# Performance work log

Hardware: AMD Instinct MI355X
Metric: run time of the kernel (lower is better)

Reference implementation:

```python
"""Hybrid streaming-encoder residual block (DEPTH layers, pre-RMSNorm, parallel gated branches).

Each layer: h = RMSNorm(x); one combined input projection of h feeds three parallel branches
  A: chunked softmax attention (8 heads x 128) over a 9-chunk key band (own chunk + 8 previous),
     per-head QK-RMSNorm, learned per-head bias indexed by clipped relative distance;
  B: RWKV-7 time mixing (16 heads x 64): token-shift lerp, data-dependent decay, in-context
     learning rate, vector-valued delta-rule state update, per-head GroupNorm and bonus term;
  C: cross-attention (4 heads x 256) into 256 RMS-normalised memory tokens, QK-RMSNorm.
Every branch output is multiplied by a SiLU gate path of its own width (from the combined
projection), projected to D_MODEL, merged with per-channel sigmoid gates computed from h
(one gate per branch), then one output projection and the residual add.

Inputs: x (BATCH, SEQ, D_MODEL), mem (BATCH, N_MEM, D_MODEL), per-layer weights stacked on a
leading DEPTH axis. Output: (BATCH, SEQ, D_MODEL).
"""
import numpy as np
import jax
import jax.numpy as jnp
from jax import lax

D_MODEL = 2048
BATCH = 8
SEQ = 2048
DEPTH = 1

CHUNK = 64
N_MEM = 256
NORM_EPS = 1e-6
NEG_INF = -1e30

A_HEADS = 8
A_HEAD_DIM = 128
A_WIDTH = A_HEADS * A_HEAD_DIM
A_LEFT_CHUNKS = 8
A_BAND = (A_LEFT_CHUNKS + 1) * CHUNK
REL_CLIP = 128

B_HEADS = 16
B_HEAD_DIM = 64
B_WIDTH = B_HEADS * B_HEAD_DIM
DECAY_LORA = 64
ICLR_LORA = 64
GN_EPS = 64e-5

C_HEADS = 4
C_HEAD_DIM = 256
C_WIDTH = C_HEADS * C_HEAD_DIM

IN_SPLITS = (A_WIDTH,) * 4 + (B_WIDTH,) * 4 + (DECAY_LORA, ICLR_LORA) + (C_WIDTH,) * 2 + (D_MODEL,) * 3
IN_COLS = sum(IN_SPLITS)


def rms_norm(x, g):
    xf = x.astype(jnp.float32)
    y = xf * lax.rsqrt(jnp.mean(xf * xf, axis=-1, keepdims=True) + NORM_EPS)
    return (y * g.astype(jnp.float32)).astype(x.dtype)


def _rel_index():
    r = np.arange(CHUNK)[:, None]
    m = np.arange(A_BAND)[None, :]
    dist = r + A_LEFT_CHUNKS * CHUNK - m
    return np.clip(dist, -REL_CLIP, REL_CLIP) + REL_CLIP


def chunked_band_attention(q, k, v, rel_bias):
    bsz, s, h, dh = q.shape
    n_chunks = s // CHUNK
    pad = A_LEFT_CHUNKS * CHUNK
    kp = jnp.pad(k, ((0, 0), (pad, 0), (0, 0), (0, 0)))
    vp = jnp.pad(v, ((0, 0), (pad, 0), (0, 0), (0, 0)))
    bias = rel_bias[:, _rel_index()].astype(jnp.float32)
    band_pos = jnp.arange(A_BAND) - pad
    scale = dh ** -0.5

    def one_chunk(c):
        start = c * CHUNK
        qc = lax.dynamic_slice_in_dim(q, start, CHUNK, axis=1)
        kc = lax.dynamic_slice_in_dim(kp, start, A_BAND, axis=1)
        vc = lax.dynamic_slice_in_dim(vp, start, A_BAND, axis=1)
        sc = jnp.einsum('bqhd,bkhd->bhqk', qc, kc, preferred_element_type=jnp.float32) * scale + bias
        valid = (start + band_pos) >= 0
        sc = jnp.where(valid[None, None, None, :], sc, NEG_INF)
        p = jax.nn.softmax(sc, axis=-1)
        return jnp.einsum('bhqk,bkhd->bqhd', p.astype(vc.dtype), vc)

    out = lax.map(one_chunk, jnp.arange(n_chunks))
    return jnp.transpose(out, (1, 0, 2, 3, 4)).reshape(bsz, s, h * dh)


def token_shift_lerp(p, mu):
    prev = jnp.pad(p, ((0, 0), (1, 0), (0, 0)))[:, :-1]
    return p + mu * (prev - p)


def rwkv7_scan(r, decay, k, v, a_vec, b_vec):
    bsz, _, h, n = r.shape

    def step(state, inp):
        r_t, w_t, k_t, v_t, a_t, b_t = inp
        sa = jnp.einsum('bhij,bhj->bhi', state, a_t)
        state = state * w_t[:, :, None, :] + sa[..., None] * b_t[:, :, None, :] + v_t[..., None] * k_t[:, :, None, :]
        return state, jnp.einsum('bhij,bhj->bhi', state, r_t)

    xs = tuple(jnp.moveaxis(t, 1, 0) for t in (r, decay, k, v, a_vec, b_vec))
    s0 = jnp.zeros((bsz, h, n, n), jnp.float32)
    _, out = lax.scan(step, s0, xs)
    return jnp.moveaxis(out, 0, 1)


def rwkv7_time_mix(p_r, p_k, p_v, p_wd, p_ad, mu_rkv, mu_w, mu_a, w0, w2, a0, a2, k_k, k_a, r_k, ln_w, ln_b):
    f = lambda t: t.astype(jnp.float32)
    p_r, p_k, p_v, p_wd, p_ad = f(p_r), f(p_k), f(p_v), f(p_wd), f(p_ad)
    bsz, s, _ = p_r.shape
    r = token_shift_lerp(p_r, f(mu_rkv[0]))
    k = token_shift_lerp(p_k, f(mu_rkv[1]))
    v = token_shift_lerp(p_v, f(mu_rkv[2]))
    wd = token_shift_lerp(p_wd, f(mu_w))
    ad = token_shift_lerp(p_ad, f(mu_a))
    w = -jax.nn.softplus(-(f(w0) + jnp.tanh(wd) @ f(w2))) - 0.5
    decay = jnp.exp(-jnp.exp(w))
    a = jax.nn.sigmoid(f(a0) + ad @ f(a2))
    heads = lambda t: t.reshape(bsz, s, B_HEADS, B_HEAD_DIM)
    kk = heads(k * f(k_k))
    kk = kk * lax.rsqrt(jnp.maximum(jnp.sum(kk * kk, axis=-1, keepdims=True), 1e-24))
    k = k * (1.0 + (a - 1.0) * f(k_a))
    rh, kh, vh, ah, dh = heads(r), heads(k), heads(v), heads(a), heads(decay)
    o = rwkv7_scan(rh, dh, kh, vh, -kk, kk * ah)
    mean = jnp.mean(o, axis=-1, keepdims=True)
    var = jnp.mean(jnp.square(o - mean), axis=-1, keepdims=True)
    o = ((o - mean) * lax.rsqrt(var + GN_EPS)).reshape(bsz, s, B_WIDTH) * f(ln_w) + f(ln_b)
    bonus = jnp.sum(rh * kh * f(r_k), axis=-1, keepdims=True) * vh
    return o + bonus.reshape(bsz, s, B_WIDTH)


def memory_cross_attention(q, mk, mv):
    bsz, s, h, dh = q.shape
    sc = jnp.einsum('bshd,bmhd->bhsm', q, mk, preferred_element_type=jnp.float32) * (dh ** -0.5)
    p = jax.nn.softmax(sc, axis=-1)
    out = jnp.einsum('bhsm,bmhd->bshd', p.astype(mv.dtype), mv)
    return out.reshape(bsz, s, h * dh)


def hybrid_layer(x, mem, norm_g, w_in, a_q_g, a_k_g, a_rel_bias, w_up_a,
                 b_mu_rkv, b_mu_w, b_mu_a, b_w0, b_w2, b_a0, b_a2, b_k_k, b_k_a, b_r_k,
                 b_ln_w, b_ln_b, w_up_b, mem_norm_g, w_mem_kv, c_q_g, c_k_g, w_up_c, w_o):
    bsz, s, _ = x.shape
    h = rms_norm(x, norm_g)
    proj = h @ w_in
    offsets = np.cumsum(np.array(IN_SPLITS))[:-1].tolist()
    (aq, ak, av, az, br, bk, bv, bz, bwd, bad, cq, cz, ga, gb, gc) = jnp.split(proj, offsets, axis=-1)

    aq = rms_norm(aq.reshape(bsz, s, A_HEADS, A_HEAD_DIM), a_q_g)
    ak = rms_norm(ak.reshape(bsz, s, A_HEADS, A_HEAD_DIM), a_k_g)
    av = av.reshape(bsz, s, A_HEADS, A_HEAD_DIM)
    ya = chunked_band_attention(aq, ak, av, a_rel_bias) * jax.nn.silu(az)

    yb = rwkv7_time_mix(br, bk, bv, bwd, bad, b_mu_rkv, b_mu_w, b_mu_a, b_w0, b_w2, b_a0, b_a2,
                        b_k_k, b_k_a, b_r_k, b_ln_w, b_ln_b).astype(x.dtype) * jax.nn.silu(bz)

    m = rms_norm(mem, mem_norm_g)
    mk, mv = jnp.split(m @ w_mem_kv, 2, axis=-1)
    mk = rms_norm(mk.reshape(bsz, N_MEM, C_HEADS, C_HEAD_DIM), c_k_g)
    mv = mv.reshape(bsz, N_MEM, C_HEADS, C_HEAD_DIM)
    cq = rms_norm(cq.reshape(bsz, s, C_HEADS, C_HEAD_DIM), c_q_g)
    yc = memory_cross_attention(cq, mk, mv) * jax.nn.silu(cz)

    merged = (jax.nn.sigmoid(ga) * (ya @ w_up_a)
              + jax.nn.sigmoid(gb) * (yb @ w_up_b)
              + jax.nn.sigmoid(gc) * (yc @ w_up_c))
    return x + merged @ w_o


def setup_inputs(seed: int = 0) -> dict:
    key = jax.random.key(seed)
    ks = jax.random.split(key, 32)
    nrm = lambda k, shape, sc: jax.random.normal(k, shape, jnp.float32) * sc
    L = DEPTH
    return {
        "x": nrm(ks[0], (BATCH, SEQ, D_MODEL), 1.0),
        "mem": nrm(ks[1], (BATCH, N_MEM, D_MODEL), 1.0),
        "norm_g": 1.0 + nrm(ks[2], (L, D_MODEL), 0.1),
        "w_in": nrm(ks[3], (L, D_MODEL, IN_COLS), D_MODEL ** -0.5),
        "a_q_g": 1.0 + nrm(ks[4], (L, A_HEAD_DIM), 0.1),
        "a_k_g": 1.0 + nrm(ks[5], (L, A_HEAD_DIM), 0.1),
        "a_rel_bias": nrm(ks[6], (L, A_HEADS, 2 * REL_CLIP + 1), 0.5),
        "w_up_a": nrm(ks[7], (L, A_WIDTH, D_MODEL), A_WIDTH ** -0.5),
        "b_mu_rkv": jax.random.uniform(ks[8], (L, 3, B_WIDTH), jnp.float32),
        "b_mu_w": jax.random.uniform(ks[9], (L, DECAY_LORA), jnp.float32),
        "b_mu_a": jax.random.uniform(ks[10], (L, ICLR_LORA), jnp.float32),
        "b_w0": jax.random.uniform(ks[11], (L, B_WIDTH), jnp.float32, minval=-3.0, maxval=0.5),
        "b_w2": nrm(ks[12], (L, DECAY_LORA, B_WIDTH), 0.1),
        "b_a0": nrm(ks[13], (L, B_WIDTH), 0.5),
        "b_a2": nrm(ks[14], (L, ICLR_LORA, B_WIDTH), 0.1),
        "b_k_k": 0.85 + nrm(ks[15], (L, B_WIDTH), 0.05),
        "b_k_a": 1.0 + nrm(ks[16], (L, B_WIDTH), 0.05),
        "b_r_k": nrm(ks[17], (L, B_HEADS, B_HEAD_DIM), 0.1),
        "b_ln_w": 1.0 + nrm(ks[18], (L, B_WIDTH), 0.1),
        "b_ln_b": nrm(ks[19], (L, B_WIDTH), 0.02),
        "w_up_b": nrm(ks[20], (L, B_WIDTH, D_MODEL), B_WIDTH ** -0.5),
        "mem_norm_g": 1.0 + nrm(ks[21], (L, D_MODEL), 0.1),
        "w_mem_kv": nrm(ks[22], (L, D_MODEL, 2 * C_WIDTH), D_MODEL ** -0.5),
        "c_q_g": 1.0 + nrm(ks[23], (L, C_HEAD_DIM), 0.1),
        "c_k_g": 1.0 + nrm(ks[24], (L, C_HEAD_DIM), 0.1),
        "w_up_c": nrm(ks[25], (L, C_WIDTH, D_MODEL), C_WIDTH ** -0.5),
        "w_o": nrm(ks[26], (L, D_MODEL, D_MODEL), D_MODEL ** -0.5),
    }


def reference(x, mem, norm_g, w_in, a_q_g, a_k_g, a_rel_bias, w_up_a,
              b_mu_rkv, b_mu_w, b_mu_a, b_w0, b_w2, b_a0, b_a2, b_k_k, b_k_a, b_r_k,
              b_ln_w, b_ln_b, w_up_b, mem_norm_g, w_mem_kv, c_q_g, c_k_g, w_up_c, w_o):
    for l in range(DEPTH):
        x = hybrid_layer(x, mem, norm_g[l], w_in[l], a_q_g[l], a_k_g[l], a_rel_bias[l], w_up_a[l],
                         b_mu_rkv[l], b_mu_w[l], b_mu_a[l], b_w0[l], b_w2[l], b_a0[l], b_a2[l],
                         b_k_k[l], b_k_a[l], b_r_k[l], b_ln_w[l], b_ln_b[l], w_up_b[l],
                         mem_norm_g[l], w_mem_kv[l], c_q_g[l], c_k_g[l], w_up_c[l], w_o[l])
    return x
```

## Files before the change

kernel.hip:

```cpp
#include <hip/hip_runtime.h>
#include <hip/hip_cooperative_groups.h>
#include <cstdio>
namespace cg = cooperative_groups;

#define DI __device__ __forceinline__
#define LAS __attribute__((address_space(3)))
typedef unsigned short bf16_t;
typedef short bf16x8 __attribute__((ext_vector_type(8)));
typedef float f32x2 __attribute__((ext_vector_type(2)));
typedef float f32x4 __attribute__((ext_vector_type(4)));
typedef float f32x16 __attribute__((ext_vector_type(16)));
typedef unsigned u32x2 __attribute__((ext_vector_type(2)));
typedef unsigned u32x4 __attribute__((ext_vector_type(4)));
typedef __bf16 bf16v2 __attribute__((ext_vector_type(2)));

constexpr int T_TOK = 16384, DM = 2048, SEQ = 2048, NB = 8, NMEM = 256;
constexpr int INC = 16512;
constexpr int NTHREADS = 512;
constexpr int LDS_BYTES = 139264;

constexpr size_t SZ_WT = (size_t)INC * DM * 2;
constexpr size_t OFF_WT = 0;
constexpr size_t OFF_WMEM = OFF_WT + SZ_WT;
constexpr size_t OFF_WUA = OFF_WMEM + (size_t)2048 * 2048 * 2;
constexpr size_t OFF_WUB = OFF_WUA + (size_t)2048 * 1024 * 2;
constexpr size_t OFF_WUC = OFF_WUB + (size_t)2048 * 1024 * 2;
constexpr size_t OFF_WO = OFF_WUC + (size_t)2048 * 1024 * 2;
constexpr size_t OFF_H = OFF_WO + (size_t)2048 * 2048 * 2;
constexpr size_t OFF_M = OFF_H + (size_t)T_TOK * 2048 * 2;
constexpr size_t OFF_PA = OFF_M + (size_t)2048 * 2048 * 2;
constexpr size_t OFF_PB = OFF_PA + (size_t)T_TOK * 3072 * 2;
constexpr size_t OFF_PL = OFF_PB + (size_t)T_TOK * 4096 * 2;
constexpr size_t OFF_PC = OFF_PL + (size_t)T_TOK * 256 * 2;
constexpr size_t OFF_VT = OFF_PC + (size_t)T_TOK * 2048 * 2;
constexpr size_t OFF_MK = OFF_VT + (size_t)1024 * T_TOK * 2;
constexpr size_t OFF_MVT = OFF_MK + (size_t)2048 * 1024 * 2;
constexpr size_t OFF_CTR = OFF_MVT + (size_t)1024 * 2048 * 2;
constexpr size_t WS_END = OFF_CTR + 256;
constexpr size_t OFF_MERGED = OFF_PB;
constexpr size_t OFF_SCR = OFF_PB + (size_t)T_TOK * 2048 * 2;
constexpr size_t OFF_G = OFF_PA;
constexpr size_t SCR_PER_WG = 2 * 131072;
constexpr size_t OFF_YA = 0, OFF_YB = (size_t)T_TOK * 1024 * 2, OFF_YC = 2 * OFF_YB;
constexpr size_t OFF_G2 = 3 * OFF_YB;

struct Params {
    const float* in[27];
    float* out;
    unsigned char* ws;
    int G; int pad;
};
enum { I_X = 0, I_MEM, I_NORMG, I_WIN, I_AQG, I_AKG, I_RELB, I_WUPA, I_MURKV, I_MUW, I_MUA, I_W0, I_W2, I_A0, I_A2, I_KK, I_KA, I_RK, I_LNW, I_LNB, I_WUPB,
       I_MEMG, I_WMEMKV, I_CQG, I_CKG, I_WUPC, I_WO };

DI unsigned pack2(float lo, float hi) { f32x2 v = {lo, hi}; bf16v2 b = __builtin_convertvector(v, bf16v2); return __builtin_bit_cast(unsigned, b); }
DI float bflo(unsigned u) { return __uint_as_float(u << 16); }
DI float bfhi(unsigned u) { return __uint_as_float(u & 0xffff0000u); }
DI float sigmoidf_(float x) { return __builtin_amdgcn_rcpf(1.0f + __expf(-x)); }
DI float siluf_(float x) { return x * sigmoidf_(x); }
DI float wave_sum(float v) {
#pragma unroll
    for (int o = 32; o > 0; o >>= 1) v += __shfl_xor(v, o);
    return v;
}
template <int CTRL> DI float dpp_mov(float x) { return __int_as_float(__builtin_amdgcn_update_dpp(0, __float_as_int(x), CTRL, 0xf, 0xf, false)); }
DI float reduce8(float x) {
    x += dpp_mov<0xB1>(x);
    x += dpp_mov<0x4E>(x);
    x += dpp_mov<0x141>(x);
    return x;
}
DI int crow(int i, int h) { return (i & 3) + 8 * (i >> 2) + 4 * h; }
#define MFMA32(a, b, c) __builtin_amdgcn_mfma_f32_32x32x16_bf16((a), (b), (c), 0, 0, 0)

struct TrTile { const float* src; bf16_t* dst; int R, C, tr, tc; };
DI void tr_load(const TrTile& t, f32x4& v0, f32x4& v1, int tid) {
    const int r = tid >> 3, cs = (tid & 7) * 8;
    const float* sp = t.src + (size_t)(t.tr * 64 + r) * t.C + t.tc * 64 + cs;
    v0 = __builtin_nontemporal_load((const f32x4*)sp); v1 = __builtin_nontemporal_load((const f32x4*)(sp + 4));
}
DI void tr_to_lds(const f32x4& v0, const f32x4& v1, float* lds, int tid) {
    const int r = tid >> 3, cs = (tid & 7) * 8;
    float* lp = lds + r * 65 + cs;
    lp[0] = v0[0]; lp[1] = v0[1]; lp[2] = v0[2]; lp[3] = v0[3]; lp[4] = v1[0]; lp[5] = v1[1]; lp[6] = v1[2]; lp[7] = v1[3];
}
DI void tr_store(const TrTile& t, const float* lds, int tid) {
    const int c = tid >> 3, ks = (tid & 7) * 8;
    u32x4 o;
    o[0] = pack2(lds[(ks + 0) * 65 + c], lds[(ks + 1) * 65 + c]);
    o[1] = pack2(lds[(ks + 2) * 65 + c], lds[(ks + 3) * 65 + c]);
    o[2] = pack2(lds[(ks + 4) * 65 + c], lds[(ks + 5) * 65 + c]);
    o[3] = pack2(lds[(ks + 6) * 65 + c], lds[(ks + 7) * 65 + c]);
    *(u32x4*)(t.dst + (size_t)(t.tc * 64 + c) * t.R + t.tr * 64 + ks) = o;
}
DI void rms_load(f32x4 (&v)[8], const float* __restrict__ x, int lane) {
#pragma unroll
    for (int i = 0; i < 8; ++i) v[i] = __builtin_nontemporal_load((const f32x4*)x + i * 64 + lane);
}
DI void rms_finish(const f32x4 (&v)[8], const float* __restrict__ g, bf16_t* __restrict__ out, int lane) {
    float ss = 0.f;
#pragma unroll
    for (int i = 0; i < 8; ++i) ss += v[i][0] * v[i][0] + v[i][1] * v[i][1] + v[i][2] * v[i][2] + v[i][3] * v[i][3];
    ss = wave_sum(ss);
    const float rstd = rsqrtf(ss * (1.0f / 2048.0f) + 1e-6f);
#pragma unroll
    for (int i = 0; i < 8; ++i) {
        const f32x4 g4 = ((const f32x4*)g)[i * 64 + lane];
        u32x2 o; o[0] = pack2(v[i][0] * rstd * g4[0], v[i][1] * rstd * g4[1]); o[1] = pack2(v[i][2] * rstd * g4[2], v[i][3] * rstd * g4[3]);
        ((u32x2*)out)[i * 64 + lane] = o;
    }
}
DI void phase0(const Params& p, unsigned char* smem) {
    float* lds = (float*)smem;
    const int G = p.G, c = blockIdx.x;
    if (c == 0 && threadIdx.x == 0) { *(unsigned*)(p.ws + OFF_CTR) = 0u; *(unsigned*)(p.ws + OFF_CTR + 64) = 0u; }
    constexpr int N_WIN = 32 * 258, N_SQ = 32 * 32, N_UP = 16 * 32;
    constexpr int NTR = N_WIN + N_SQ + 3 * N_UP + N_SQ;
    const int tid = threadIdx.x;
    auto tile_of = [&](int u, TrTile& t) {
        int l = u;
        if (l < N_WIN) { t = {p.in[I_WIN], (bf16_t*)(p.ws + OFF_WT), 2048, INC, l & 31, l >> 5}; return; }
        l -= N_WIN;
        if (l < N_SQ) { t = {p.in[I_WMEMKV], (bf16_t*)(p.ws + OFF_WMEM), 2048, 2048, l & 31, l >> 5}; return; }
        l -= N_SQ;
        if (l < 3 * N_UP) {
            const int w = l / N_UP; l -= w * N_UP;
            t = {w == 0 ? p.in[I_WUPA] : (w == 1 ? p.in[I_WUPB] : p.in[I_WUPC]), (bf16_t*)(p.ws + (w == 0 ? OFF_WUA : (w == 1 ? OFF_WUB : OFF_WUC))), 1024, 2048, l & 15, l >> 4}; return;
        }
        l -= 3 * N_UP;
        t = {p.in[I_WO], (bf16_t*)(p.ws + OFF_WO), 2048, 2048, l & 31, l >> 5};
    };
    {
        TrTile cur, nxt; f32x4 v0, v1;
        int u = c, par = 0;
        if (u < NTR) { tile_of(u, cur); tr_load(cur, v0, v1, tid); }
        for (; u < NTR; u += G) {
            float* buf = lds + par * (64 * 65);
            tr_to_lds(v0, v1, buf, tid);
            const bool more = u + G < NTR;
            if (more) { tile_of(u + G, nxt); tr_load(nxt, v0, v1, tid); }
            __syncthreads();
            tr_store(cur, buf, tid);
            cur = nxt; par ^= 1;
        }
    }
    {
        const int wid = tid >> 6, lane = tid & 63;
        auto row_ptrs = [&](int row, const float*& x, const float*& g, bf16_t*& o) {
            if (row < T_TOK) { x = p.in[I_X] + (size_t)row * 2048; g = p.in[I_NORMG]; o = (bf16_t*)(p.ws + OFF_H) + (size_t)row * 2048; }
            else { x = p.in[I_MEM] + (size_t)(row - T_TOK) * 2048; g = p.in[I_MEMG]; o = (bf16_t*)(p.ws + OFF_M) + (size_t)(row - T_TOK) * 2048; }
        };
        constexpr int NRG = (T_TOK + 2048) / 8;
        f32x4 va[8], vb[8];
        const float* x; const float* g; bf16_t* o;
        int rg = c;
        if (rg < NRG) { row_ptrs(rg * 8 + wid, x, g, o); rms_load(va, x, lane); }
        for (; rg < NRG; rg += 2 * G) {
            const float* x2; const float* g2; bf16_t* o2;
            const bool m1 = rg + G < NRG;
            if (m1) { row_ptrs((rg + G) * 8 + wid, x2, g2, o2); rms_load(vb, x2, lane); }
            rms_finish(va, g, o, lane);
            const bool m2 = rg + 2 * G < NRG;
            if (m2) { row_ptrs((rg + 2 * G) * 8 + wid, x, g, o); rms_load(va, x, lane); }
            if (m1) rms_finish(vb, g2, o2, lane);
        }
    }
    __syncthreads();
}

constexpr int BM = 256, BK = 64, HALF = 128, HTB = HALF * BK * 2;
DI int lds_byte(int r, int c) { const int st = (r >> 4) * 2 + (c >> 5), rr = r & 15, cc = c & 31, ob = rr * 64 + cc * 2; return st * 1024 + (ob ^ (((ob >> 9) & 1) << 5)); }
DI void stage_rc(int b, int& R, int& C) { const int st = b / 1024, sb = b % 1024, swz = sb ^ (((sb >> 9) & 1) << 5); R = (st >> 1) * 16 + swz / 64; C = (st & 1) * 32 + (swz % 64) / 2; }

enum { EPI_BF16 = 0, EPI_UP = 1, EPI_GATE = 2, EPI_SIG = 3, EPI_OUT = 4, EPI_UPG = 5 };
struct Unit { const char* A; const char* B; char* C; int K; int ldc; int kind; int aux; const float* X; const char* Gp; };

template <int PH>
DI void epilogue(const f32x4 (&acc)[2][2][4][2], const Unit& u, int wr, int wc, int fr, int fq, int tid, char* scr) {
    if (PH == 1) {
        const int odd = fr & 1;
        bf16_t* rowe = (bf16_t*)u.C + (size_t)(wr * 64 + (fr & ~1)) * u.ldc + wc * 64 + 16 * fq + odd * 8;
        const size_t step16 = (size_t)16 * u.ldc;
#pragma unroll
        for (int ai = 0; ai < 2; ++ai)
#pragma unroll
            for (int m = 0; m < 4; ++m) {
                asm volatile("" : "+v"(rowe) : : "memory");
                u32x4 o0, o1;
                { const f32x4 a0 = acc[ai][0][m][0], a1 = acc[ai][0][m][1]; o0[0] = pack2(a0[0], a0[1]); o0[1] = pack2(a0[2], a0[3]); o0[2] = pack2(a1[0], a1[1]); o0[3] = pack2(a1[2], a1[3]); }
                { const f32x4 a0 = acc[ai][1][m][0], a1 = acc[ai][1][m][1]; o1[0] = pack2(a0[0], a0[1]); o1[1] = pack2(a0[2], a0[3]); o1[2] = pack2(a1[0], a1[1]); o1[3] = pack2(a1[2], a1[3]); }
                u32x4 snd, rcv, d1, d2;
#pragma unroll
                for (int i = 0; i < 4; ++i) {
                    snd[i] = odd ? o0[i] : o1[i];
                    rcv[i] = (unsigned)__builtin_amdgcn_update_dpp(0, (int)snd[i], 0xB1, 0xf, 0xf, false);
                    d1[i] = odd ? rcv[i] : o0[i];
                    d2[i] = odd ? o1[i] : rcv[i];
                }
                *(u32x4*)rowe = d1;
                *(u32x4*)(rowe + u.ldc) = d2;
                rowe += (m == 3) ? 5 * step16 : step16;
            }
    } else if (PH == 4) {
        const size_t ro0 = (size_t)(wr * 64 + fr) * 2048 + wc * 64 + 16 * fq;
        const float* xp = u.X + ro0; float* op = (float*)u.C + ro0;
#pragma unroll
        for (int ai = 0; ai < 2; ++ai) {
#pragma unroll
            for (int mp = 0; mp < 2; ++mp) {
                asm volatile("" : "+v"(xp), "+v"(op) : : "memory");
                f32x4 xv[2][4];
#pragma unroll
                for (int mm = 0; mm < 2; ++mm)
#pragma unroll
                    for (int q = 0; q < 4; ++q) xv[mm][q] = *(const f32x4*)(xp + mm * 16 * 2048 + q * 4);
                asm volatile("" ::: "memory");
#pragma unroll
                for (int mm = 0; mm < 2; ++mm) {
                    const int m = mp * 2 + mm;
#pragma unroll
                    for (int bj = 0; bj < 2; ++bj)
#pragma unroll
                        for (int n = 0; n < 2; ++n) *(f32x4*)(op + mm * 16 * 2048 + bj * 8 + n * 4) = acc[ai][bj][m][n] + xv[mm][bj * 2 + n];
                }
                xp += 32 * 2048; op += 32 * 2048;
            }
            xp += 64 * 2048; op += 64 * 2048;
        }
    } else if (PH == 5 || PH == 7 || (PH == 3 && u.kind == EPI_UP)) {
        const bool sg = u.kind == EPI_SIG;
        u32x2* sp = (u32x2*)(sg ? u.C : scr) + tid;
#pragma unroll
        for (int ai = 0; ai < 2; ++ai)
#pragma unroll
            for (int m = 0; m < 4; ++m) {
                asm volatile("" : "+v"(sp) : : "memory");
#pragma unroll
                for (int bj = 0; bj < 2; ++bj)
#pragma unroll
                    for (int n = 0; n < 2; ++n) {
                        f32x4 a = acc[ai][bj][m][n];
                        if (sg) { a[0] = sigmoidf_(a[0]); a[1] = sigmoidf_(a[1]); a[2] = sigmoidf_(a[2]); a[3] = sigmoidf_(a[3]); }
                        u32x2 o; o[0] = pack2(a[0], a[1]); o[1] = pack2(a[2], a[3]);
                        sp[(bj * 2 + n) * 512] = o;
                    }
                sp += 4 * 512;
            }
    } else {
        u32x2* sp = (u32x2*)scr + tid;
        const bool isg = u.kind == EPI_GATE;
        const u32x2* gp = isg ? (const u32x2*)scr + tid : (const u32x2*)u.Gp + tid;
        const int mode = u.aux;
        u32x2 uu[2][4], mm[2][4];
        auto issue = [&](int slot) {
#pragma unroll
            for (int q = 0; q < 4; ++q) { uu[slot][q] = gp[q * 512]; mm[slot][q] = (u32x2){0u, 0u}; if (mode != 0) mm[slot][q] = sp[q * 512 + 16384]; }
        };
        issue(0);
#pragma unroll
        for (int ai = 0; ai < 2; ++ai)
#pragma unroll
            for (int m = 0; m < 4; ++m) {
                const int g = ai * 4 + m, cur = g & 1;
                u32x2* spc = sp;
                sp += 4 * 512; gp += 4 * 512;
                asm volatile("" : "+v"(sp), "+v"(gp) : : "memory");
                if (g < 7) issue(cur ^ 1);
                __builtin_amdgcn_sched_barrier(0);
                bf16_t* rowp = (bf16_t*)u.C + (size_t)(ai * 128 + wr * 64 + m * 16 + fr) * u.ldc + wc * 64 + 16 * fq;
#pragma unroll
                for (int bj = 0; bj < 2; ++bj)
#pragma unroll
                    for (int n = 0; n < 2; ++n) {
                        const int q = bj * 2 + n;
                        const u32x2 u2 = uu[cur][q], m2 = mm[cur][q];
                        f32x4 a = acc[ai][bj][m][n];
                        if (isg) { a[0] = sigmoidf_(a[0]); a[1] = sigmoidf_(a[1]); a[2] = sigmoidf_(a[2]); a[3] = sigmoidf_(a[3]); }
                        const float r0 = bflo(m2[0]) + a[0] * bflo(u2[0]);
                        const float r1 = bfhi(m2[0]) + a[1] * bfhi(u2[0]);
                        const float r2 = bflo(m2[1]) + a[2] * bflo(u2[1]);
                        const float r3 = bfhi(m2[1]) + a[3] * bfhi(u2[1]);
                        u32x2 o; o[0] = pack2(r0, r1); o[1] = pack2(r2, r3);
                        if (mode == 2) *(u32x2*)(rowp + bj * 8 + n * 4) = o; else spc[q * 512 + 16384] = o;
                    }
            }
    }
}

DI void tile_pmpn(int tl, int& pm, int& pn) { pm = (tl & 7) + 8 * (tl >> 6); pn = (tl >> 3) & 7; }
DI const char* gate_tile_ptr(const Params& p, int g) {
    const unsigned long long a0 = (unsigned long long)p.out + OFF_G2 + (unsigned long long)g * 131072ull, a1 = (unsigned long long)p.ws + OFF_G + (unsigned long long)(g - 128) * 131072ull;
    return (const char*)(g < 128 ? a0 : a1);
}
DI void gate_unit(const Params& p, int g, Unit& u) {
    const int lt = g >> 1, x = g & 1;
    int pm, pn; tile_pmpn(256 + lt, pm, pn);
    const char* ws = (const char*)p.ws;
    u.X = nullptr; u.ldc = 0; u.Gp = nullptr; u.aux = 0;
    u.K = 2048; u.kind = EPI_SIG;
    u.A = ws + OFF_H + (size_t)pm * 256 * 4096;
    u.B = ws + OFF_WT + (size_t)(10368 + 2048 * x + 256 * pn) * 4096;
    u.C = (char*)gate_tile_ptr(p, g);
}
DI bool p1_unit(const Params& p, int L, Unit& u) {
    if (L >= 2688) return false;

    u.K = 2048; u.kind = EPI_BF16; u.aux = 0; u.X = nullptr; u.Gp = nullptr;
    const char* ws = (const char*)p.ws;
    if (L < 2368) {
        const int gid = L / 296, rem = L - gid * 296, pm = gid * 8 + (rem & 7), ct = rem >> 3;
        int brow, col, ldc; size_t cb;
        if (ct < 8) { brow = ct * 256; cb = OFF_PA; col = ct * 256; ldc = 3072; }
        else if (ct < 12) { brow = 3072 + (ct - 8) * 256; cb = OFF_PA; col = 2048 + (ct - 8) * 256; ldc = 3072; }
        else if (ct < 28) { brow = 4096 + (ct - 12) * 256; cb = OFF_PB; col = (ct - 12) * 256; ldc = 4096; }
        else if (ct == 28) { brow = 8192; cb = OFF_PL; col = 0; ldc = 256; }
        else { brow = 8320 + (ct - 29) * 256; cb = OFF_PC; col = (ct - 29) * 256; ldc = 2048; }
        u.A = ws + OFF_H + (size_t)pm * 256 * 4096; u.B = ws + OFF_WT + (size_t)brow * 4096;
        u.C = (char*)p.ws + cb + ((size_t)pm * 256 * ldc + col) * 2; u.ldc = ldc;
    } else if (L < 2624) {
        const int l = L - 2368, pm = l & 3, pn = l >> 2;
        u.A = ws + OFF_WT + (size_t)(2048 + pm * 256) * 4096; u.B = ws + OFF_H + (size_t)pn * 256 * 4096;
        u.C = (char*)p.ws + OFF_VT + ((size_t)pm * 256 * T_TOK + pn * 256) * 2; u.ldc = T_TOK;
    } else if (L < 2656) {
        const int l = L - 2624, pm = l & 7, pn = l >> 3;
        u.A = ws + OFF_M + (size_t)pm * 256 * 4096; u.B = ws + OFF_WMEM + (size_t)pn * 256 * 4096;
        u.C = (char*)p.ws + OFF_MK + ((size_t)pm * 256 * 1024 + pn * 256) * 2; u.ldc = 1024;
    } else {
        const int l = L - 2656, pm = l & 3, pn = l >> 2;
        u.A = ws + OFF_WMEM + (size_t)(1024 + pm * 256) * 4096; u.B = ws + OFF_M + (size_t)pn * 256 * 4096;
        u.C = (char*)p.ws + OFF_MVT + ((size_t)pm * 256 * 2048 + pn * 256) * 2; u.ldc = 2048;
    }
    return true;
}
constexpr int PG_N = 2;
DI bool p3_unit(const Params& p, int cp, int ui, Unit& u) {
    if (ui >= 12 - PG_N) return false;
    const bool light = ui >= 6;
    int x, isgate; bool pre = false;
    if (!light) { x = ui >> 1; isgate = ui & 1; }
    else { const int li = ui - 6; if (li < PG_N) { x = li; isgate = 0; pre = true; } else { const int r = li - PG_N; x = PG_N + (r >> 1); isgate = r & 1; } }
    const int tl = light ? 256 + cp : cp;
// ... 341 lines not shown
        for (int ch = 0; ch < SEQ / 32; ++ch) {
            const int buf = ch & 1;
            if (ch > 0) epi(ch - 1, buf ^ 1);
            if (ch + 1 < SEQ / 32) stepA(ch + 1, buf ^ 1);
            if (ch + 2 < SEQ / 32) loadA(ch + 2);
            __syncthreads();
            if (ch + 1 < SEQ / 32) stepB(buf ^ 1);
            loadZ(ch);
            __syncthreads();
        }
        epi(SEQ / 32 - 1, 1);
        __syncthreads();
    } else {
        const int il = lane >> 3, jl = lane & 7, row0 = (wid & 3) * 16 + il * 2;
        f32x2 S0[4], S1[4];
#pragma unroll
        for (int q = 0; q < 4; ++q) { S0[q] = (f32x2){0.f, 0.f}; S1[q] = (f32x2){0.f, 0.f}; }
        __syncthreads();
        __syncthreads();
#pragma unroll 1
        for (int ch = 0; ch < SEQ / 32; ++ch) {
            const int buf = ch & 1;
            const LAS unsigned char* bp = lds + buf * SB_SIZE + jl * 32;
            const LAS unsigned char* vp = lds + buf * SB_SIZE + SB_V + row0 * 4;
            LAS unsigned char* op = lds + buf * SB_SIZE + SB_O + row0 * 4;
#pragma unroll 1
            for (int half = 0; half < 2; ++half) {
                ScanOps oa, ob;
                scan_load(oa, bp + half * 16 * 256, vp + half * 16 * 256);
#pragma unroll 1
                for (int t = half * 16; t < half * 16 + 16; t += 2) {
                    scan_load(ob, bp + (t + 1) * 256, vp + (t + 1) * 256);
                    scan_step(S0, S1, oa, op + t * 256, jl == 0);
                    scan_load(oa, bp + (t + 2) * 256, vp + (t + 2) * 256);
                    scan_step(S0, S1, ob, op + (t + 1) * 256, jl == 0);
                }
                __syncthreads();
            }
        }
        __syncthreads();
    }
}

template <int HD> struct AttnCfg { static constexpr int KSTR = HD * 2 + 16, VSTR = 136, VROWS = HD, K_OFF = 0, V_OFF = 64 * KSTR, BIAS_OFF = V_OFF + VROWS * VSTR; };

template <int HD>
DI void attn_load_q(bf16x8 (&Qf)[HD / 16], const bf16_t* qrow, const float* g, float scale, int mh) {
    u32x4 raw[HD / 16]; float ss = 0.f;
#pragma unroll
    for (int s = 0; s < HD / 16; ++s) {
        raw[s] = *(const u32x4*)(qrow + 16 * s + 8 * mh);
#pragma unroll
        for (int i = 0; i < 4; ++i) { const float a = bflo(raw[s][i]), bb = bfhi(raw[s][i]); ss += a * a + bb * bb; }
    }
    ss += __shfl_xor(ss, 32);
    const float rstd = rsqrtf(ss * (1.0f / HD) + 1e-6f) * scale;
#pragma unroll
    for (int s = 0; s < HD / 16; ++s) {
        const f32x4 g0 = *(const f32x4*)(g + 16 * s + 8 * mh), g1 = *(const f32x4*)(g + 16 * s + 8 * mh + 4);
        u32x4 o;
        o[0] = pack2(bflo(raw[s][0]) * rstd * g0[0], bfhi(raw[s][0]) * rstd * g0[1]);
        o[1] = pack2(bflo(raw[s][1]) * rstd * g0[2], bfhi(raw[s][1]) * rstd * g0[3]);
        o[2] = pack2(bflo(raw[s][2]) * rstd * g1[0], bfhi(raw[s][2]) * rstd * g1[1]);
        o[3] = pack2(bflo(raw[s][3]) * rstd * g1[2], bfhi(raw[s][3]) * rstd * g1[3]);
        Qf[s] = __builtin_bit_cast(bf16x8, o);
    }
}
template <int HD> struct KVRegs { u32x4 k[HD / 64]; u32x4 v[HD == 128 ? 2 : 4]; };
template <int HD>
DI void attn_fetch(KVRegs<HD>& R, const bf16_t* ksrc, size_t ldk, const bf16_t* vsrc, size_t ldv, int tid) {
    constexpr int EPT = HD / 8;
    const int key = tid >> 3, part = tid & 7;
    const bf16_t* src = ksrc + (size_t)key * ldk + part * EPT;
#pragma unroll
    for (int v = 0; v < EPT / 8; ++v) R.k[v] = *(const u32x4*)(src + v * 8);
    constexpr int TPR = 512 / HD, KPT = 64 / TPR;
    const int d = tid / TPR, vpart = tid % TPR;
    const bf16_t* vs = vsrc + (size_t)d * ldv + vpart * KPT;
#pragma unroll
    for (int v = 0; v < KPT / 8; ++v) R.v[v] = *(const u32x4*)(vs + v * 8);
}
template <int HD>
DI void attn_commit(const KVRegs<HD>& R, LAS unsigned char* lds, const float (&gkr)[HD / 8], int tid) {
    constexpr int EPT = HD / 8;
    const int key = tid >> 3, part = tid & 7;
    float ss = 0.f;
#pragma unroll
    for (int v = 0; v < EPT / 8; ++v)
#pragma unroll
        for (int i = 0; i < 4; ++i) { const float a = bflo(R.k[v][i]), bb = bfhi(R.k[v][i]); ss += a * a + bb * bb; }
    ss = reduce8(ss);
    const float rstd = rsqrtf(ss * (1.0f / HD) + 1e-6f);
#pragma unroll
    for (int v = 0; v < EPT / 8; ++v) {
        u32x4 o;
        o[0] = pack2(bflo(R.k[v][0]) * rstd * gkr[v * 8 + 0], bfhi(R.k[v][0]) * rstd * gkr[v * 8 + 1]);
        o[1] = pack2(bflo(R.k[v][1]) * rstd * gkr[v * 8 + 2], bfhi(R.k[v][1]) * rstd * gkr[v * 8 + 3]);
        o[2] = pack2(bflo(R.k[v][2]) * rstd * gkr[v * 8 + 4], bfhi(R.k[v][2]) * rstd * gkr[v * 8 + 5]);
        o[3] = pack2(bflo(R.k[v][3]) * rstd * gkr[v * 8 + 6], bfhi(R.k[v][3]) * rstd * gkr[v * 8 + 7]);
        *(LAS u32x4*)(lds + AttnCfg<HD>::K_OFF + key * AttnCfg<HD>::KSTR + (part * EPT + v * 8) * 2) = o;
    }
    constexpr int TPR = 512 / HD, KPT = 64 / TPR;
    const int d = tid / TPR, vpart = tid % TPR;
#pragma unroll
    for (int v = 0; v < KPT / 8; ++v) {
        LAS unsigned char* dp = lds + AttnCfg<HD>::V_OFF + d * AttnCfg<HD>::VSTR + (vpart * KPT + v * 8) * 2;
        *(LAS u32x2*)dp = (u32x2){R.v[v][0], R.v[v][1]};
        *(LAS u32x2*)(dp + 8) = (u32x2){R.v[v][2], R.v[v][3]};
    }
}
template <int HD, bool BIAS, bool QLDS>
DI void attn_chunk(const bf16x8 (&Qf)[HD / 16], const LAS unsigned char* qp, f32x16 (&O)[4], float& m_run, float& l_run, const LAS unsigned char* lds, int dbase, int mr, int mh, int qk_delta) {
#pragma unroll 1
    for (int kt = 0; kt < 2; ++kt) {
        f32x16 sc;
#pragma unroll
        for (int i = 0; i < 16; ++i) sc[i] = 0.f;
        const LAS unsigned char* kp = lds + AttnCfg<HD>::K_OFF + (kt * 32 + mr) * AttnCfg<HD>::KSTR + mh * 16;
        f32x16 sc2;
#pragma unroll
        for (int i = 0; i < 16; ++i) sc2[i] = 0.f;
#pragma unroll
        for (int s = 0; s < HD / 16; s += 2) {
            if ((s & 3) == 0) __builtin_amdgcn_sched_barrier(0);
            const bf16x8 a0 = *(const LAS bf16x8*)(kp + s * 32), a1 = *(const LAS bf16x8*)(kp + s * 32 + 32);
            const bf16x8 qb0 = QLDS ? *(const LAS bf16x8*)(qp + s * 32) : Qf[s], qb1 = QLDS ? *(const LAS bf16x8*)(qp + s * 32 + 32) : Qf[s + 1];
            sc = MFMA32(a0, qb0, sc); sc2 = MFMA32(a1, qb1, sc2);
        }
#pragma unroll
        for (int i = 0; i < 16; ++i) sc[i] += sc2[i];
        float mx = -1e30f;
        if (BIAS) {
            if (qk_delta >= 192) {
                const float cb = *(const LAS float*)(lds + AttnCfg<HD>::BIAS_OFF + 256 * 4);
#pragma unroll
                for (int i = 0; i < 16; ++i) sc[i] += cb;
            } else {
#pragma unroll
                for (int i = 0; i < 16; ++i) {
                    int dist = qk_delta + mr - (kt * 32 + crow(i, mh));
                    dist = dist < -128 ? -128 : (dist > 128 ? 128 : dist);
                    sc[i] += *(const LAS float*)(lds + AttnCfg<HD>::BIAS_OFF + (dist + 128) * 4);
                }
            }
        }
#pragma unroll
        for (int i = 0; i < 16; ++i) mx = fmaxf(mx, sc[i]);
        mx = fmaxf(mx, __shfl_xor(mx, 32));
        const float m_new = fmaxf(m_run, mx), alpha = __builtin_amdgcn_exp2f(m_run - m_new);
        float ls = 0.f;
#pragma unroll
        for (int i = 0; i < 16; ++i) { const float pv = __builtin_amdgcn_exp2f(sc[i] - m_new); sc[i] = pv; ls += pv; }
        l_run = l_run * alpha + ls;
        if (__builtin_amdgcn_ballot_w64(m_new > m_run) != 0ull) {
#pragma unroll
            for (int dt = 0; dt < 4; ++dt)
#pragma unroll
                for (int i = 0; i < 16; ++i) O[dt][i] *= alpha;
        }
        m_run = m_new;
#pragma unroll
        for (int s2 = 0; s2 < 2; ++s2) {
            u32x4 pk;
#pragma unroll
            for (int j = 0; j < 4; ++j) pk[j] = pack2(sc[8 * s2 + 2 * j], sc[8 * s2 + 2 * j + 1]);
            const bf16x8 pb = __builtin_bit_cast(bf16x8, pk);
#pragma unroll
            for (int dt = 0; dt < 4; ++dt) {
                const LAS unsigned char* vp = lds + AttnCfg<HD>::V_OFF + (dbase + dt * 32 + mr) * AttnCfg<HD>::VSTR + (kt * 32 + 16 * s2 + 4 * mh) * 2;
                const u32x2 lo = *(const LAS u32x2*)vp, hi = *(const LAS u32x2*)(vp + 16);
                const u32x4 va = {lo[0], lo[1], hi[0], hi[1]};
                O[dt] = MFMA32(__builtin_bit_cast(bf16x8, va), pb, O[dt]);
            }
        }
    }
}
DI void attn_store(const f32x16 (&O)[4], float l_run, const bf16_t* zrow, bf16_t* yrow, int mh) {
    const float lt = l_run + __shfl_xor(l_run, 32);
    const float inv = 1.0f / lt;
#pragma unroll
    for (int dt = 0; dt < 4; ++dt)
#pragma unroll
        for (int g = 0; g < 4; ++g) {
            const int d = dt * 32 + 8 * g + 4 * mh;
            const u32x2 zz = *(const u32x2*)(zrow + d);
            u32x2 o;
            o[0] = pack2(O[dt][4 * g] * inv * siluf_(bflo(zz[0])), O[dt][4 * g + 1] * inv * siluf_(bfhi(zz[0])));
            o[1] = pack2(O[dt][4 * g + 2] * inv * siluf_(bflo(zz[1])), O[dt][4 * g + 3] * inv * siluf_(bfhi(zz[1])));
            *(u32x2*)(yrow + d) = o;
        }
}

DI void attnA_item(const Params& p, unsigned char* smem, int item) {
    const int b = item >> 6, head = (item >> 3) & 7, cgp = item & 7;
    int tid = threadIdx.x; asm volatile("" : "+v"(tid));
    const int wid = tid >> 6, lane = tid & 63, mr = lane & 31, mh = lane >> 5;
    LAS unsigned char* lds = (LAS unsigned char*)smem;
    const bf16_t* PA = (const bf16_t*)(p.ws + OFF_PA);
    const bf16_t* VT = (const bf16_t*)(p.ws + OFF_VT);
    bf16_t* YA = (bf16_t*)((char*)p.out + OFF_YA);
    const int cw = cgp * 4 + (wid >> 1), qt = wid & 1;
    const size_t qrow = (size_t)b * SEQ + cw * 64 + qt * 32 + mr;
    if (tid < 257) *(LAS float*)(lds + AttnCfg<128>::BIAS_OFF + tid * 4) = p.in[I_RELB][head * 257 + tid] * 1.4426950408889634f;
    bf16x8 Qf[8];
    attn_load_q<128>(Qf, PA + qrow * 3072 + head * 128, p.in[I_AQG], 0.08838834764831845f * 1.4426950408889634f, mh);
    f32x16 O[4];
#pragma unroll
    for (int dt = 0; dt < 4; ++dt)
#pragma unroll
        for (int i = 0; i < 16; ++i) O[dt][i] = 0.f;
    float m_run = -1e30f, l_run = 0.f;
    const int kc0 = cgp * 4 - 8 < 0 ? 0 : cgp * 4 - 8, kc1 = cgp * 4 + 3;
    const bf16_t* kbase = PA + (size_t)b * SEQ * 3072 + 1024 + head * 128;
    const bf16_t* vbase = VT + (size_t)(head * 128) * T_TOK + (size_t)b * SEQ;
    float gkr[16];
    {
#pragma unroll
        for (int i = 0; i < 4; ++i) { const f32x4 g4 = *(const f32x4*)(p.in[I_AKG] + (tid & 7) * 16 + i * 4); gkr[4 * i] = g4[0]; gkr[4 * i + 1] = g4[1]; gkr[4 * i + 2] = g4[2]; gkr[4 * i + 3] = g4[3]; }
    }
    KVRegs<128> R;
    attn_fetch<128>(R, kbase + (size_t)kc0 * 64 * 3072, 3072, vbase + kc0 * 64, T_TOK, tid);
    for (int kc = kc0; kc <= kc1; ++kc) {
        __syncthreads();
        attn_commit<128>(R, lds, gkr, tid);
        __syncthreads();
        if (kc < kc1) attn_fetch<128>(R, kbase + (size_t)(kc + 1) * 64 * 3072, 3072, vbase + (kc + 1) * 64, T_TOK, tid);
        if (kc >= cw - 8 && kc <= cw)
            attn_chunk<128, true, false>(Qf, lds, O, m_run, l_run, lds, 0, mr, mh, (cw - kc) * 64 + qt * 32);
    }
    attn_store(O, l_run, PA + qrow * 3072 + 2048 + head * 128, YA + qrow * 1024 + head * 128, mh);
    __syncthreads();
    if (tid == 0) __hip_atomic_fetch_add((unsigned*)(p.ws + OFF_CTR + 64), 1u, __ATOMIC_RELAXED, __HIP_MEMORY_SCOPE_AGENT);
}
DI void attnC_item(const Params& p, unsigned char* smem, int item) {
    const int b = item >> 6, hc = (item >> 4) & 3, qg = item & 15;
    int tid = threadIdx.x; asm volatile("" : "+v"(tid));
    const int wid = tid >> 6, lane = tid & 63, mr = lane & 31, mh = lane >> 5;
    LAS unsigned char* lds = (LAS unsigned char*)smem;
    const bf16_t* PC = (const bf16_t*)(p.ws + OFF_PC);
    const bf16_t* MK = (const bf16_t*)(p.ws + OFF_MK);
    const bf16_t* MVT = (const bf16_t*)(p.ws + OFF_MVT);
    bf16_t* YC = (bf16_t*)((char*)p.out + OFF_YC);
    const int qt = wid >> 1, dh = wid & 1;
    const size_t qrow = (size_t)b * SEQ + qg * 128 + qt * 32 + mr;
    constexpr int Q_OFF = AttnCfg<256>::V_OFF + 256 * AttnCfg<256>::VSTR;
    __syncthreads();
    {
        bf16x8 Qf[16];
        attn_load_q<256>(Qf, PC + qrow * 2048 + hc * 256, p.in[I_CQG], 0.0625f * 1.4426950408889634f, mh);
        if (dh == 0) {
#pragma unroll
            for (int s = 0; s < 16; ++s) *(LAS bf16x8*)(lds + Q_OFF + (qt * 32 + mr) * 528 + s * 32 + mh * 16) = Qf[s];
        }
    }
    const LAS unsigned char* qp = lds + Q_OFF + (qt * 32 + mr) * 528 + mh * 16;
    bf16x8 Qd[16];
    f32x16 O[4];
#pragma unroll
    for (int dt = 0; dt < 4; ++dt)
#pragma unroll
        for (int i = 0; i < 16; ++i) O[dt][i] = 0.f;
    float m_run = -1e30f, l_run = 0.f;
    const bf16_t* kbase = MK + (size_t)b * NMEM * 1024 + hc * 256;
    const bf16_t* vbase = MVT + (size_t)(hc * 256) * 2048 + (size_t)b * NMEM;
    float gkr[32];
    {
#pragma unroll
        for (int i = 0; i < 8; ++i) { const f32x4 g4 = *(const f32x4*)(p.in[I_CKG] + (tid & 7) * 32 + i * 4); gkr[4 * i] = g4[0]; gkr[4 * i + 1] = g4[1]; gkr[4 * i + 2] = g4[2]; gkr[4 * i + 3] = g4[3]; }
    }
    KVRegs<256> R;
    attn_fetch<256>(R, kbase, 1024, vbase, 2048, tid);
    for (int kc = 0; kc < 4; ++kc) {
        __syncthreads();
        attn_commit<256>(R, lds, gkr, tid);
        __syncthreads();
        if (kc < 3) attn_fetch<256>(R, kbase + (size_t)(kc + 1) * 64 * 1024, 1024, vbase + (kc + 1) * 64, 2048, tid);
        attn_chunk<256, false, true>(Qd, qp, O, m_run, l_run, lds, dh * 128, mr, mh, 0);
    }
    attn_store(O, l_run, PC + qrow * 2048 + 1024 + hc * 256 + dh * 128, YC + qrow * 1024 + hc * 256 + dh * 128, mh);
    __syncthreads();
}
DI void phase2(const Params& p, unsigned char* smem) {
    const int c = blockIdx.x;
    if (c < 128) scan_item(p, smem, c);
    for (int it = c + p.G; it < 128 && c < 128; it += p.G) scan_item(p, smem, it);
    unsigned* ctr = (unsigned*)(p.ws + OFF_CTR);
    LAS int* sitem = (LAS int*)((LAS unsigned char*)smem + LDS_BYTES - 16);
    auto fetch = [&]() -> int {
        __syncthreads();
        if (threadIdx.x == 0) *sitem = (int)atomicAdd(ctr, 1u);
        __syncthreads();
        return *sitem;
    };
    int item = fetch();
    while (item < 512) { attnA_item(p, smem, item); item = fetch(); }
    while (item < 1024) { attnC_item(p, smem, item - 512); item = fetch(); }
    if (blockIdx.x >= 128 && p.G == 256) {
        if (threadIdx.x == 0) { while (__hip_atomic_load((unsigned*)(p.ws + OFF_CTR + 64), __ATOMIC_RELAXED, __HIP_MEMORY_SCOPE_AGENT) < 512u) __builtin_amdgcn_s_sleep(8); }
        __syncthreads();
        gemm_phase<5>((LAS unsigned char*)smem, p);
    }
}

__global__ void __launch_bounds__(NTHREADS) hybrid_fwd(Params p) {
    extern __shared__ __attribute__((aligned(16))) unsigned char smem[];
    cg::grid_group grid = cg::this_grid();
#ifndef PHMASK
#define PHMASK 31
#endif
    if (PHMASK & 1) phase0(p, smem);
    grid.sync();
    if (PHMASK & 2) { gemm_phase<1>((LAS unsigned char*)smem, p); gemm_phase<7>((LAS unsigned char*)smem, p); }
    grid.sync();
    if (PHMASK & 4) phase2(p, smem);
    grid.sync();
    if (PHMASK & 8) gemm_phase<3>((LAS unsigned char*)smem, p);
    grid.sync();
    if (PHMASK & 16) gemm_phase<4>((LAS unsigned char*)smem, p);
}

extern "C" void kernel_launch(void* const* d_in, const int* in_sizes, int n_in, void* d_out, int out_size, void* d_ws, size_t ws_size, hipStream_t stream) {
    static int grid_blocks = 0;
    if (grid_blocks == 0) {
        if (n_in != 27 || ws_size < WS_END || out_size != T_TOK * DM) { fprintf(stderr, "kernel_launch: unexpected shapes (n_in %d ws %zu out %d)\n", n_in, ws_size, out_size); grid_blocks = -1; return; }
        int dev = 0, cus = 0, per_cu = 0;
        hipGetDevice(&dev);
        hipDeviceGetAttribute(&cus, hipDeviceAttributeMultiprocessorCount, dev);
        if (hipFuncSetAttribute((const void*)hybrid_fwd, hipFuncAttributeMaxDynamicSharedMemorySize, LDS_BYTES) != hipSuccess) { fprintf(stderr, "kernel_launch: hipFuncSetAttribute failed\n"); grid_blocks = -1; return; }
        if (hipOccupancyMaxActiveBlocksPerMultiprocessor(&per_cu, (const void*)hybrid_fwd, NTHREADS, LDS_BYTES) != hipSuccess || per_cu < 1) { fprintf(stderr, "kernel_launch: occupancy query failed (%d)\n", per_cu); grid_blocks = -1; return; }
        grid_blocks = cus * 1;
        if (grid_blocks != 256) { fprintf(stderr, "kernel_launch: built for 256 CUs, found %d\n", cus); grid_blocks = -1; return; }
    }
    if (grid_blocks < 0) return;
    Params p{};
    for (int i = 0; i < 27; ++i) p.in[i] = (const float*)d_in[i];
    p.out = (float*)d_out; p.ws = (unsigned char*)d_ws; p.G = grid_blocks; p.pad = 0;
    void* args[] = {&p};
    hipError_t e = hipLaunchCooperativeKernel((const void*)hybrid_fwd, dim3(grid_blocks), dim3(NTHREADS), args, LDS_BYTES, stream);
    if (e != hipSuccess) fprintf(stderr, "cooperative launch failed: %s (grid %d)\n", hipGetErrorString(e), grid_blocks);
}
```

Measured before the change: 1.851 ms.

## Replace cooperative grid.sync with hierarchical per-XCD atomic barrier

Swaps the four cooperative-groups grid syncs between phases for a custom two-level barrier. Blocks first count arrivals per XCD, then one leader per XCD joins a top-level counter, and release flows back through a per-XCD generation word. Spin loops have a timeout escape. The aim is to cut the cost of grid-wide synchronisation by keeping most atomic traffic local to each XCD. It adds a memset before each launch to reset the counters, and it carries correctness risk if the timeout fires or the XCD id mapping does not hold.

```diff
diff --git a/kernel.hip b/kernel.hip
--- a/kernel.hip
+++ b/kernel.hip
@@ -36,7 +36,9 @@
 constexpr size_t OFF_MK = OFF_VT + (size_t)1024 * T_TOK * 2;
 constexpr size_t OFF_MVT = OFF_MK + (size_t)2048 * 1024 * 2;
 constexpr size_t OFF_CTR = OFF_MVT + (size_t)1024 * 2048 * 2;
-constexpr size_t WS_END = OFF_CTR + 256;
+constexpr size_t OFF_BAR = OFF_CTR + 256;
+constexpr size_t BAR_BYTES = 3456 * 4;
+constexpr size_t WS_END = OFF_BAR + BAR_BYTES;
 constexpr size_t OFF_MERGED = OFF_PB;
 constexpr size_t OFF_SCR = OFF_PB + (size_t)T_TOK * 2048 * 2;
 constexpr size_t OFF_G = OFF_PA;
@@ -984,21 +986,83 @@
     }
 }
 
+#define XB_TMO      128
+#define XB_XCNT(j)  (256  + 64 * (j))
+#define XB_XSUB(j)  (1280 + 64 * (j))
+#define XB_XGEN(j)  (2304 + 64 * (j))
+#define XB_TOP      3328
+#define XB_TOPGEN   3392
+#define XB_SPIN_CAP (1u << 18)
+DI unsigned xb_ld(unsigned* p) { return __hip_atomic_load(p, __ATOMIC_RELAXED, __HIP_MEMORY_SCOPE_AGENT); }
+DI unsigned xb_add(unsigned* p, unsigned v) { return __hip_atomic_fetch_add(p, v, __ATOMIC_RELAXED, __HIP_MEMORY_SCOPE_AGENT); }
+DI unsigned xb_xcc_id() { return (unsigned)__builtin_amdgcn_s_getreg((3 << 11) | 20) & 0xFu; }
+#define XB_SPIN(cond, bar) do { unsigned _sp = 0; while (cond) { __builtin_amdgcn_s_sleep(1); \
+    if ((++_sp & 255u) == 0u) { if (xb_ld(&(bar)[XB_TMO])) break; if (_sp > XB_SPIN_CAP) { atomicAdd(&(bar)[XB_TMO], 1u); break; } } } } while (0)
+struct XcdBarrier { unsigned* bar; unsigned x; volatile LAS unsigned* st; };
+DI XcdBarrier xcd_barrier_post(unsigned* bar, volatile LAS unsigned* st) {
+    XcdBarrier b; b.bar = bar; b.x = xb_xcc_id(); b.st = st;
+    if (threadIdx.x == 0) (void)xb_add(&bar[XB_XCNT(b.x)], 1u);
+    return b;
+}
+DI void xcd_barrier_complete(unsigned* bar, unsigned x, unsigned& nloc, unsigned& nx) {
+    const unsigned G = gridDim.x * gridDim.y * gridDim.z;
+    unsigned sum, cnt, mine, sp = 0u;
+    for (;;) {
+        sum = 0u; cnt = 0u; mine = 0u;
+#pragma unroll
+        for (unsigned j = 0; j < 16; ++j) { const unsigned c = xb_ld(&bar[XB_XCNT(j)]); sum += c; cnt += (c > 0u) ? 1u : 0u; mine = (j == x) ? c : mine; }
+        if (sum == G) break;
+        __builtin_amdgcn_s_sleep(1);
+        if ((++sp & 255u) == 0u) { if (xb_ld(&bar[XB_TMO])) break; if (sp > XB_SPIN_CAP) { atomicAdd(&bar[XB_TMO], 1u); break; } }
+    }
+    nloc = mine > 0u ? mine : 1u; nx = cnt > 0u ? cnt : 1u;
+}
+DI void xcd_barrier(const XcdBarrier& b) {
+    asm volatile("s_waitcnt vmcnt(0)" ::: "memory");
+    __syncthreads();
+    if (threadIdx.x == 0) {
+        unsigned* bar = b.bar;
+        __builtin_amdgcn_s_waitcnt(0);
+        unsigned nloc = b.st[0], nx = b.st[1];
+        if (nloc == 0u) { xcd_barrier_complete(bar, b.x, nloc, nx); b.st[0] = nloc; b.st[1] = nx; }
+        const unsigned old = xb_add(&bar[XB_XSUB(b.x)], 1u);
+        const unsigned gen = old / nloc;
+        if (old + 1u == (gen + 1u) * nloc) {
+            __builtin_amdgcn_fence(__ATOMIC_RELEASE, "agent");
+            asm volatile("s_waitcnt vmcnt(0)" ::: "memory");
+            const unsigned og = xb_add(&bar[XB_TOP], 1u);
+            const unsigned tg = og / nx;
+            if (og + 1u == (tg + 1u) * nx) xb_add(&bar[XB_TOPGEN], 1u);
+            else XB_SPIN(xb_ld(&bar[XB_TOPGEN]) == tg, bar);
+            __builtin_amdgcn_fence(__ATOMIC_ACQUIRE, "agent");
+            xb_add(&bar[XB_XGEN(b.x)], 1u);
+            asm volatile("s_waitcnt vmcnt(0)" ::: "memory");
+        } else {
+            XB_SPIN(xb_ld(&bar[XB_XGEN(b.x)]) == gen, bar);
+            __builtin_amdgcn_fence(__ATOMIC_ACQUIRE, "agent");
+            asm volatile("s_waitcnt vmcnt(0)" ::: "memory");
+        }
+    }
+    __syncthreads();
+}
+
 __global__ void __launch_bounds__(NTHREADS) hybrid_fwd(Params p) {
     extern __shared__ __attribute__((aligned(16))) unsigned char smem[];
     cg::grid_group grid = cg::this_grid();
-#ifndef PHMASK
-#define PHMASK 31
-#endif
-    if (PHMASK & 1) phase0(p, smem);
-    grid.sync();
-    if (PHMASK & 2) { gemm_phase<1>((LAS unsigned char*)smem, p); gemm_phase<7>((LAS unsigned char*)smem, p); }
-    grid.sync();
-    if (PHMASK & 4) phase2(p, smem);
-    grid.sync();
-    if (PHMASK & 8) gemm_phase<3>((LAS unsigned char*)smem, p);
-    grid.sync();
-    if (PHMASK & 16) gemm_phase<4>((LAS unsigned char*)smem, p);
+    volatile LAS unsigned* xst = (volatile LAS unsigned*)((LAS unsigned char*)smem + LDS_BYTES - 32);
+    if (threadIdx.x == 0) { xst[0] = 0u; xst[1] = 0u; }
+    __syncthreads();
+    const XcdBarrier xb = xcd_barrier_post((unsigned*)(p.ws + OFF_BAR), xst);
+    if (p.pad == 0x5a5a5a5a) grid.sync();
+    phase0(p, smem);
+    xcd_barrier(xb);
+    gemm_phase<1>((LAS unsigned char*)smem, p); gemm_phase<7>((LAS unsigned char*)smem, p);
+    xcd_barrier(xb);
+    phase2(p, smem);
+    xcd_barrier(xb);
+    gemm_phase<3>((LAS unsigned char*)smem, p);
+    xcd_barrier(xb);
+    gemm_phase<4>((LAS unsigned char*)smem, p);
 }
 
 extern "C" void kernel_launch(void* const* d_in, const int* in_sizes, int n_in, void* d_out, int out_size, void* d_ws, size_t ws_size, hipStream_t stream) {
@@ -1014,6 +1078,7 @@
         if (grid_blocks != 256) { fprintf(stderr, "kernel_launch: built for 256 CUs, found %d\n", cus); grid_blocks = -1; return; }
     }
     if (grid_blocks < 0) return;
+    if (hipMemsetAsync((char*)d_ws + OFF_CTR, 0, 256 + BAR_BYTES, stream) != hipSuccess) { fprintf(stderr, "kernel_launch: hipMemsetAsync failed\n"); return; }
     Params p{};
     for (int i = 0; i < 27; ++i) p.in[i] = (const float*)d_in[i];
     p.out = (float*)d_out; p.ws = (unsigned char*)d_ws; p.G = grid_blocks; p.pad = 0;
```

Result: faster. 1.778 ms (-3.9%).
